# Kernel tuning notes

Measured on AMD Instinct MI355X. Metric: run time of the kernel, lower is better.

Reference implementation:

```python
"""One inference step (1 layer) of a hybrid decoder: parallel gated branches
(short gated convolution, S5 diagonal state-space, cross-attention into 256
memory tokens), merged by per-channel sigmoid gates, one output projection.

Inputs
  x_prompt      (BATCH, SEQ, D_MODEL)        new prompt sequences, positions 0..SEQ-1
  x_sample      (DEC_BATCH, DEC_SEQ, D_MODEL) new tokens at positions PAST_LEN..PAST_LEN+DEC_SEQ-1
  mem_prompt    (BATCH, MEM_LEN, D_MODEL)    memory tokens of the prompt requests
  cache_mem_k   (DEPTH, DEC_BATCH, MEM_LEN, N_HEADS, HEAD_DIM)  memory keys of sample requests
  cache_mem_v   (DEPTH, DEC_BATCH, MEM_LEN, N_HEADS, HEAD_DIM)  memory values of sample requests
  state_conv    (DEPTH, DEC_BATCH, CONV_W-1, E_CONV)  last conv-input rows (C*h)
  state_ssm_re  (DEPTH, DEC_BATCH, N_GROUPS, P_STATE) S5 complex state, real part
  state_ssm_im  (DEPTH, DEC_BATCH, N_GROUPS, P_STATE) S5 complex state, imaginary part
  weights (see setup_inputs)

Returns the tuple
  (y_prompt     (BATCH, SEQ, D_MODEL),
   y_sample     (DEC_BATCH, DEC_SEQ, D_MODEL),
   new_mem_k_prompt   (DEPTH, BATCH, MEM_LEN, N_HEADS, HEAD_DIM),
   new_mem_v_prompt   (DEPTH, BATCH, MEM_LEN, N_HEADS, HEAD_DIM),
   new_conv_prompt    (DEPTH, BATCH, CONV_W-1, E_CONV),
   new_ssm_re_prompt  (DEPTH, BATCH, N_GROUPS, P_STATE),
   new_ssm_im_prompt  (DEPTH, BATCH, N_GROUPS, P_STATE),
   new_conv_sample    (DEPTH, DEC_BATCH, CONV_W-1, E_CONV),
   new_ssm_re_sample  (DEPTH, DEC_BATCH, N_GROUPS, P_STATE),
   new_ssm_im_sample  (DEPTH, DEC_BATCH, N_GROUPS, P_STATE))
"""
import math
import jax, jax.numpy as jnp
from jax import lax
import numpy as np

D_MODEL = 2048
BATCH = 4
SEQ = 2048
DEPTH = 1
DEC_BATCH = 128
DEC_SEQ = 4

E_CONV = D_MODEL // 2
CONV_W = 3
E_SSM = D_MODEL // 2
GROUP = 16
N_GROUPS = E_SSM // GROUP
P_STATE = 64
N_HEADS = 4
HEAD_DIM = D_MODEL // 8
E_ATTN = N_HEADS * HEAD_DIM
MEM_LEN = 256
N_BRANCH = 3
N_IN = 4 * E_CONV + 2 * E_SSM + 2 * E_ATTN + N_BRANCH * D_MODEL
EPS = 1e-6


def _rmsnorm(x, g):
    x32 = x.astype(jnp.float32)
    y = x32 * lax.rsqrt(jnp.mean(x32 * x32, axis=-1, keepdims=True) + EPS)
    return (y * g.astype(jnp.float32)).astype(x.dtype)


def _split_points():
    sizes = [E_CONV, E_CONV, E_CONV, E_CONV, E_SSM, E_SSM, E_ATTN, E_ATTN]
    return list(np.cumsum(sizes))


def _combine(e1, e2):
    a1r, a1i, b1r, b1i = e1
    a2r, a2i, b2r, b2i = e2
    ar = a1r * a2r - a1i * a2i
    ai = a1r * a2i + a1i * a2r
    br = a2r * b1r - a2i * b1i + b2r
    bi = a2r * b1i + a2i * b1r + b2i
    return (ar, ai, br, bi)


def _s5(u, s0_re, s0_im, lam_re, lam_im, log_dt, b_re, b_im, c_re, c_im, d_skip):
    """S5 layer: per group g, s_t = Abar s_{t-1} + Bbar u_t (complex diagonal, ZOH),
    y_t = Re(C s_t) + D * u_t.  u: (B, L, E_SSM); s0: (B, G, P)."""
    bsz, L, _ = u.shape
    u32 = u.astype(jnp.float32).reshape(bsz, L, N_GROUPS, GROUP)
    dt = jnp.exp(log_dt.astype(jnp.float32))[:, None]
    lr = lam_re.astype(jnp.float32)
    li = lam_im.astype(jnp.float32)
    mag = jnp.exp(lr * dt)
    ang = li * dt
    ar = mag * jnp.cos(ang)
    ai = mag * jnp.sin(ang)
    den = lr * lr + li * li
    fr = ((ar - 1.0) * lr + ai * li) / den
    fi = (ai * lr - (ar - 1.0) * li) / den
    br32 = b_re.astype(jnp.float32)
    bi32 = b_im.astype(jnp.float32)
    bbr = fr[..., None] * br32 - fi[..., None] * bi32
    bbi = fr[..., None] * bi32 + fi[..., None] * br32
    xr = jnp.einsum('blgc,gpc->blgp', u32, bbr)
    xi = jnp.einsum('blgc,gpc->blgp', u32, bbi)
    s0r = s0_re.astype(jnp.float32)
    s0i = s0_im.astype(jnp.float32)
    xr = xr.at[:, 0].add(ar * s0r - ai * s0i)
    xi = xi.at[:, 0].add(ar * s0i + ai * s0r)
    a_r = jnp.broadcast_to(ar, xr.shape)
    a_i = jnp.broadcast_to(ai, xr.shape)
    _, _, sr, si = lax.associative_scan(_combine, (a_r, a_i, xr, xi), axis=1)
    y = (jnp.einsum('blgp,gcp->blgc', sr, c_re.astype(jnp.float32))
         - jnp.einsum('blgp,gcp->blgc', si, c_im.astype(jnp.float32)))
    y = y.reshape(bsz, L, E_SSM) + d_skip.astype(jnp.float32) * u32.reshape(bsz, L, E_SSM)
    return y.astype(u.dtype), sr[:, -1], si[:, -1]


def _layer(x, mem_k, mem_v, conv_prev, s_re, s_im, p):
    """One hybrid layer: x (B, L, D_MODEL) -> x + W_out(sum_b gate_b * branch_b)."""
    bsz, L, _ = x.shape
    h = _rmsnorm(x, p['norm_g'])
    proj = h @ p['w_in']
    cb, cc, ch, cz, su, sz, aq, az, gpre = jnp.split(proj, _split_points(), axis=-1)

    v = cc * ch
    pad = jnp.concatenate([conv_prev.astype(v.dtype), v], axis=1)
    w = p['conv_w']
    conv = w[0] * pad[:, :L] + w[1] * pad[:, 1:L + 1] + w[2] * pad[:, 2:L + 2]
    conv_out = (cb * conv * jax.nn.silu(cz)) @ p['w_conv_out']
    new_conv = pad[:, L:]

    ys, new_re, new_im = _s5(su, s_re, s_im, p['lam_re'], p['lam_im'], p['log_dt'],
                             p['b_re'], p['b_im'], p['c_re'], p['c_im'], p['d_skip'])
    ys = jax.nn.gelu(ys * jax.nn.silu(sz))
    ssm_out = (ys @ p['w_glu_a']) * jax.nn.sigmoid(ys @ p['w_glu_b'])

    q = aq.reshape(bsz, L, N_HEADS, HEAD_DIM)
    scores = jnp.einsum('blhd,bmhd->bhlm', q, mem_k).astype(jnp.float32) * (HEAD_DIM ** -0.5)
    probs = jax.nn.softmax(scores, axis=-1).astype(mem_v.dtype)
    o = jnp.einsum('bhlm,bmhd->blhd', probs, mem_v).reshape(bsz, L, E_ATTN)
    attn_out = (o * jax.nn.silu(az)) @ p['w_attn_out']

    g = jax.nn.sigmoid(gpre).reshape(bsz, L, N_BRANCH, D_MODEL)
    merged = g[:, :, 0] * conv_out + g[:, :, 1] * ssm_out + g[:, :, 2] * attn_out
    return x + merged @ p['w_out'], new_conv, new_re, new_im


def setup_inputs(seed: int = 0) -> dict:
    key = jax.random.key(seed)
    ks = jax.random.split(key, 32)
    f = jnp.float32
    nrm = lambda k, shape, s: jax.random.normal(k, shape, f) * s
    lam_im0 = math.pi * jnp.arange(P_STATE, dtype=f)
    return {
        'x_prompt': nrm(ks[0], (BATCH, SEQ, D_MODEL), 1.0),
        'x_sample': nrm(ks[1], (DEC_BATCH, DEC_SEQ, D_MODEL), 1.0),
        'mem_prompt': nrm(ks[2], (BATCH, MEM_LEN, D_MODEL), 1.0),
        'cache_mem_k': nrm(ks[3], (DEPTH, DEC_BATCH, MEM_LEN, N_HEADS, HEAD_DIM), 1.0),
        'cache_mem_v': nrm(ks[4], (DEPTH, DEC_BATCH, MEM_LEN, N_HEADS, HEAD_DIM), 1.0),
        'state_conv': nrm(ks[5], (DEPTH, DEC_BATCH, CONV_W - 1, E_CONV), 0.5),
        'state_ssm_re': nrm(ks[6], (DEPTH, DEC_BATCH, N_GROUPS, P_STATE), 0.5),
        'state_ssm_im': nrm(ks[7], (DEPTH, DEC_BATCH, N_GROUPS, P_STATE), 0.5),
        'norm_g': 1.0 + nrm(ks[8], (DEPTH, D_MODEL), 0.02),
        'mem_norm_g': 1.0 + nrm(ks[9], (DEPTH, D_MODEL), 0.02),
        'w_in': nrm(ks[10], (DEPTH, D_MODEL, N_IN), D_MODEL ** -0.5),
        'conv_w': nrm(ks[11], (DEPTH, CONV_W, E_CONV), CONV_W ** -0.5),
        'w_conv_out': nrm(ks[12], (DEPTH, E_CONV, D_MODEL), E_CONV ** -0.5),
        'ssm_lambda_re': -0.5 + nrm(ks[13], (DEPTH, N_GROUPS, P_STATE), 0.01),
        'ssm_lambda_im': lam_im0 + nrm(ks[14], (DEPTH, N_GROUPS, P_STATE), 0.01),
        'ssm_log_dt': jax.random.uniform(ks[15], (DEPTH, N_GROUPS), f, math.log(1e-3), math.log(1e-1)),
        'ssm_b_re': nrm(ks[16], (DEPTH, N_GROUPS, P_STATE, GROUP), GROUP ** -0.5),
        'ssm_b_im': nrm(ks[17], (DEPTH, N_GROUPS, P_STATE, GROUP), GROUP ** -0.5),
        'ssm_c_re': nrm(ks[18], (DEPTH, N_GROUPS, GROUP, P_STATE), P_STATE ** -0.5),
        'ssm_c_im': nrm(ks[19], (DEPTH, N_GROUPS, GROUP, P_STATE), P_STATE ** -0.5),
        'ssm_d': 1.0 + nrm(ks[20], (DEPTH, E_SSM), 0.1),
        'w_glu_a': nrm(ks[21], (DEPTH, E_SSM, D_MODEL), E_SSM ** -0.5),
        'w_glu_b': nrm(ks[22], (DEPTH, E_SSM, D_MODEL), E_SSM ** -0.5),
        'w_mem_k': nrm(ks[23], (DEPTH, D_MODEL, E_ATTN), D_MODEL ** -0.5),
        'w_mem_v': nrm(ks[24], (DEPTH, D_MODEL, E_ATTN), D_MODEL ** -0.5),
        'w_attn_out': nrm(ks[25], (DEPTH, E_ATTN, D_MODEL), E_ATTN ** -0.5),
        'w_out': nrm(ks[26], (DEPTH, D_MODEL, D_MODEL), D_MODEL ** -0.5),
        'final_norm_g': 1.0 + nrm(ks[27], (D_MODEL,), 0.02),
    }


def reference(x_prompt, x_sample, mem_prompt, cache_mem_k, cache_mem_v, state_conv,
              state_ssm_re, state_ssm_im, norm_g, mem_norm_g, w_in, conv_w, w_conv_out,
              ssm_lambda_re, ssm_lambda_im, ssm_log_dt, ssm_b_re, ssm_b_im, ssm_c_re,
              ssm_c_im, ssm_d, w_glu_a, w_glu_b, w_mem_k, w_mem_v, w_attn_out, w_out,
              final_norm_g):
    xp = x_prompt
    xs = x_sample
    mk_p, mv_p, cv_p, sr_p, si_p = [], [], [], [], []
    cv_s, sr_s, si_s = [], [], []
    for l in range(DEPTH):
        p = {
            'norm_g': norm_g[l], 'w_in': w_in[l], 'conv_w': conv_w[l],
            'w_conv_out': w_conv_out[l], 'lam_re': ssm_lambda_re[l],
            'lam_im': ssm_lambda_im[l], 'log_dt': ssm_log_dt[l], 'b_re': ssm_b_re[l],
            'b_im': ssm_b_im[l], 'c_re': ssm_c_re[l], 'c_im': ssm_c_im[l],
            'd_skip': ssm_d[l], 'w_glu_a': w_glu_a[l], 'w_glu_b': w_glu_b[l],
            'w_attn_out': w_attn_out[l], 'w_out': w_out[l],
        }
        mem_n = _rmsnorm(mem_prompt, mem_norm_g[l])
        mk = (mem_n @ w_mem_k[l]).reshape(BATCH, MEM_LEN, N_HEADS, HEAD_DIM)
        mv = (mem_n @ w_mem_v[l]).reshape(BATCH, MEM_LEN, N_HEADS, HEAD_DIM)
        zc = jnp.zeros((BATCH, CONV_W - 1, E_CONV), xp.dtype)
        zs = jnp.zeros((BATCH, N_GROUPS, P_STATE), jnp.float32)
        xp, ncp, nrp, nip = _layer(xp, mk, mv, zc, zs, zs, p)
        mk_p.append(mk); mv_p.append(mv); cv_p.append(ncp); sr_p.append(nrp); si_p.append(nip)
        xs, ncs, nrs, nis = _layer(xs, cache_mem_k[l], cache_mem_v[l], state_conv[l],
                                   state_ssm_re[l], state_ssm_im[l], p)
        cv_s.append(ncs); sr_s.append(nrs); si_s.append(nis)
    y_prompt = _rmsnorm(xp, final_norm_g)
    y_sample = _rmsnorm(xs, final_norm_g)
    return (y_prompt, y_sample, jnp.stack(mk_p), jnp.stack(mv_p), jnp.stack(cv_p),
            jnp.stack(sr_p), jnp.stack(si_p), jnp.stack(cv_s), jnp.stack(sr_s),
            jnp.stack(si_s))
```

## Files before the change

### kernel.hip

```cpp
#include <hip/hip_runtime.h>
#include <hip/hip_cooperative_groups.h>
#include <cstdio>
namespace cg = cooperative_groups;

#define LAS __attribute__((address_space(3)))
typedef unsigned short bf16_t;
typedef short bf16x8 __attribute__((ext_vector_type(8)));
typedef float f32x4 __attribute__((ext_vector_type(4)));
typedef unsigned u32x4 __attribute__((ext_vector_type(4)));
typedef unsigned u32x2 __attribute__((ext_vector_type(2)));

constexpr int DM = 2048, NPROMPT = 8192, NSAMPLE = 512, MTOK = 8704, NIN = 14336;
constexpr int OFF_CB = 0, OFF_CC = 1024, OFF_CH = 2048, OFF_CZ = 3072, OFF_SU = 4096, OFF_SZ = 5120, OFF_AQ = 6144, OFF_AZ = 7168, OFF_G = 8192;
constexpr int LDS_BYTES = 131072;
constexpr size_t O_Y = 0, O_MK = 17825792, O_MV = 18874368, O_CP = 19922944, O_RP = 19931136, O_IP = 19947520, O_CS = 19963904, O_RS = 20226048, O_IS = 20750336;
constexpr size_t WS_WIN = 0;
constexpr size_t WS_WGB = WS_WIN + (size_t)NIN * DM * 2;
constexpr size_t WS_WGA = WS_WGB + 4194304;
constexpr size_t WS_WC = WS_WGA + 4194304;
constexpr size_t WS_WA = WS_WC + 4194304;
constexpr size_t WS_WO = WS_WA + 4194304;
constexpr size_t WS_WK = WS_WO + 8388608;
constexpr size_t WS_WV = WS_WK + 4194304;
constexpr size_t WS_H = WS_WV + 4194304;
constexpr size_t WS_MEMN = WS_H + (size_t)MTOK * DM * 2;
constexpr size_t WS_PROJ = WS_MEMN + 4194304;
constexpr size_t WS_KB = WS_PROJ + (size_t)MTOK * NIN * 2;
constexpr size_t WS_VT = WS_KB + 2097152;
constexpr size_t WS_YS = WS_VT + 2097152;
constexpr size_t WS_ACONV = WS_YS + (size_t)MTOK * 1024 * 2;
constexpr size_t WS_OATT = WS_ACONV + (size_t)MTOK * 1024 * 2;
constexpr size_t WS_SS = WS_OATT + (size_t)MTOK * 1024 * 2;
constexpr size_t WS_END = WS_SS + (size_t)MTOK * 32 * 4;
constexpr size_t WS_MERGED = WS_WIN, WS_TMP = WS_H;

struct P {
    const float *x_prompt, *x_sample, *mem_prompt, *cache_k, *cache_v, *state_conv, *state_re, *state_im, *norm_g, *mem_norm_g, *w_in, *conv_w, *w_conv_out,
        *lam_re, *lam_im, *log_dt, *b_re, *b_im, *c_re, *c_im, *ssm_d, *w_glu_a, *w_glu_b, *w_mem_k, *w_mem_v, *w_attn_out, *w_out, *final_g;
    float* out; unsigned char* ws;
};

__device__ __forceinline__ unsigned cvt_pk_bf16(float lo, float hi) { unsigned r; asm("v_cvt_pk_bf16_f32 %0, %1, %2" : "=v"(r) : "v"(lo), "v"(hi)); return r; }
__device__ __forceinline__ float bf_lo(unsigned w) { return __uint_as_float(w << 16); }
__device__ __forceinline__ float bf_hi(unsigned w) { return __uint_as_float(w & 0xffff0000u); }
__device__ __forceinline__ float sigmoidf_(float x) { return 1.0f / (1.0f + __expf(-x)); }
__device__ __forceinline__ float siluf_(float x) { return x / (1.0f + __expf(-x)); }
__device__ __forceinline__ float gelu_tanh(float x) { const float u = 1.5957691216057308f * (x + 0.044715f * x * x * x); return x / (1.0f + __expf(-u)); }
__device__ __forceinline__ bf16x8 pack8(const f32x4 a, const f32x4 b) {
    u32x4 w; w.x = cvt_pk_bf16(a[0], a[1]); w.y = cvt_pk_bf16(a[2], a[3]); w.z = cvt_pk_bf16(b[0], b[1]); w.w = cvt_pk_bf16(b[2], b[3]);
    return __builtin_bit_cast(bf16x8, w);
}
__device__ __forceinline__ u32x4 pack8u(const f32x4 a, const f32x4 b) {
    u32x4 w; w.x = cvt_pk_bf16(a[0], a[1]); w.y = cvt_pk_bf16(a[2], a[3]); w.z = cvt_pk_bf16(b[0], b[1]); w.w = cvt_pk_bf16(b[2], b[3]); return w;
}
__device__ __forceinline__ void unpack8(const u32x4 w, float (&f)[8]) {
    f[0] = bf_lo(w.x); f[1] = bf_hi(w.x); f[2] = bf_lo(w.y); f[3] = bf_hi(w.y); f[4] = bf_lo(w.z); f[5] = bf_hi(w.z); f[6] = bf_lo(w.w); f[7] = bf_hi(w.w);
}
__device__ __forceinline__ int otid() { int t = threadIdx.x; asm volatile("" : "+v"(t)); return t; }
#define MFMA16(a, b, c) __builtin_amdgcn_mfma_f32_16x16x32_bf16((a), (b), (c), 0, 0, 0)

namespace pg8 {
constexpr int BM = 256, BK = 64, HALF = 128, HTB = HALF * BK * 2, STAGE_BYTES = 8 * HTB;
__device__ __forceinline__ int lds_byte(int r, int c) { const int st = (r >> 4) * 2 + (c >> 5), rr = r & 15, cc = c & 31, ob = rr * 64 + cc * 2; return st * 1024 + (ob ^ (((ob >> 9) & 1) << 5)); }
__device__ __forceinline__ void stage_rc(int b, int& R, int& C) { const int st = b / 1024, sb = b % 1024, swz = sb ^ (((sb >> 9) & 1) << 5); R = (st >> 1) * 16 + swz / 64; C = (st & 1) * 32 + (swz % 64) / 2; }
__device__ __forceinline__ int perm32(int rho) { const int n = rho >> 4, i = rho & 15; return 8 * (i >> 2) + 4 * n + (i & 3); }
struct Unit { const char* a; const char* b; int pm, pn, kind; };

template <class Sched, class Epi>
__device__ __forceinline__ void gemm_phase(LAS unsigned char* lds, const int K, const Sched& S, const Epi& E) {
    const int tid = otid(), wid = __builtin_amdgcn_readfirstlane(tid >> 6), lane = tid & 63, wr = wid >> 2, wc = wid & 3, fr = lane & 15, fq = lane >> 4;
    const int nt = K / BK;
    unsigned voffA[2], voffB[2];
#pragma unroll
    for (int i = 0; i < 2; ++i) { int R, C; stage_rc(tid * 16 + i * 8192, R, C); const int Rb = (R & ~31) + perm32(R & 31);
        voffA[i] = (unsigned)(R * K + C) * 2u; voffB[i] = (unsigned)(Rb * K + C) * 2u; }
    const size_t kstep = (size_t)(BK * 2);
    const size_t hstep = (size_t)HALF * K * 2;
    const unsigned ldsw = (unsigned)wid * 1024u;
    const int aoff = lds_byte(wr * 64 + fr, fq * 8), boff = lds_byte(wc * 32 + fr, fq * 8);
#define PG8_SA(b, h) (((b) * 2 + (h)) * HTB)
#define PG8_SB(b, h) ((4 + (b) * 2 + (h)) * HTB)
#define PG8_STAGE(bufoff, gbase, voff) do { _Pragma("unroll") for (int _i = 0; _i < 2; ++_i) \
        __builtin_amdgcn_global_load_lds((const unsigned*)((const char*)(gbase) + (voff)[_i]), (LAS unsigned*)(lds + (bufoff) + ldsw + _i * 8192), 16, 0, 0); } while (0)
#define PG8_LDA(dst, b, h) do { _Pragma("unroll") for (int m = 0; m < 4; ++m) _Pragma("unroll") for (int k = 0; k < 2; ++k) dst[m][k] = *(const LAS bf16x8*)(lds + PG8_SA(b, h) + aoff + m * 2048 + k * 1024); } while (0)
#define PG8_LDB(dst, b, h) do { _Pragma("unroll") for (int n = 0; n < 2; ++n) _Pragma("unroll") for (int k = 0; k < 2; ++k) dst[n][k] = *(const LAS bf16x8*)(lds + PG8_SB(b, h) + boff + n * 2048 + k * 1024); } while (0)
#define PG8_MMA(ai, bj, At, Bt) do { __builtin_amdgcn_s_setprio(1); _Pragma("unroll") for (int m = 0; m < 4; ++m) _Pragma("unroll") for (int n = 0; n < 2; ++n) _Pragma("unroll") for (int k = 0; k < 2; ++k) \
        acc[ai][bj][m][n] = __builtin_amdgcn_mfma_f32_16x16x32_bf16(Bt[n][k], At[m][k], acc[ai][bj][m][n], 0, 0, 0); __builtin_amdgcn_s_setprio(0); } while (0)
#define PG8_WAIT_V(n) asm volatile("s_waitcnt vmcnt(" #n ")" ::: "memory")
#define PG8_WAIT_L(n) asm volatile("s_waitcnt lgkmcnt(" #n ")" ::: "memory")
#define PG8_BAR __builtin_amdgcn_s_barrier()
#define PG8_SCHED __builtin_amdgcn_sched_barrier(0)
    Unit cur, nxt; int ui = 0;
    if (!S.next(0, cur)) return;
    f32x4 acc[2][2][4][2];
#pragma unroll
    for (int a = 0; a < 2; ++a)
#pragma unroll
        for (int b = 0; b < 2; ++b)
#pragma unroll
            for (int m = 0; m < 4; ++m)
#pragma unroll
                for (int n = 0; n < 2; ++n) acc[a][b][m][n] = (f32x4){0.f, 0.f, 0.f, 0.f};
    bf16x8 At[4][2], B0[2][2], B1[2][2];
    const char* cA = cur.a; const char* cB = cur.b;
    PG8_STAGE(PG8_SB(0, 0), cB, voffB); PG8_STAGE(PG8_SA(0, 0), cA, voffA); PG8_STAGE(PG8_SB(0, 1), cB + hstep, voffB); PG8_STAGE(PG8_SA(0, 1), cA + hstep, voffA);
    if (wr == 1) PG8_BAR;
    PG8_WAIT_V(4); PG8_BAR;
    PG8_STAGE(PG8_SB(1, 0), cB + kstep, voffB); PG8_STAGE(PG8_SA(1, 0), cA + kstep, voffA); PG8_STAGE(PG8_SB(1, 1), cB + hstep + kstep, voffB);
    PG8_WAIT_V(6); PG8_BAR;
    for (;;) {
        const bool has_next = S.next(ui + 1, nxt);
        const char* nA = has_next ? nxt.a : cA; const char* nB = has_next ? nxt.b : cB;
        for (int t = 0; t < nt; t += 2) {
            const bool last = (t == nt - 2);
            const char* a1 = cA + (size_t)(t + 1) * kstep;
            const char* a2 = last ? nA : cA + (size_t)(t + 2) * kstep; const char* b2 = last ? nB : cB + (size_t)(t + 2) * kstep;
            const char* a3 = a2 + kstep; const char* b3 = b2 + kstep;
// ... 19 lines not shown
        if (!keep) {
#pragma unroll
            for (int a = 0; a < 2; ++a)
#pragma unroll
                for (int b = 0; b < 2; ++b)
#pragma unroll
                    for (int m = 0; m < 4; ++m)
#pragma unroll
                        for (int n = 0; n < 2; ++n) acc[a][b][m][n] = (f32x4){0.f, 0.f, 0.f, 0.f};
        }
        cur = nxt; cA = nA; cB = nB; ++ui;
    }
    PG8_WAIT_V(0);
    if (wr == 0) PG8_BAR;
    PG8_BAR;
#undef PG8_SA
#undef PG8_SB
#undef PG8_STAGE
#undef PG8_LDA
#undef PG8_LDB
#undef PG8_MMA
#undef PG8_WAIT_V
#undef PG8_WAIT_L
#undef PG8_BAR
#undef PG8_SCHED
}
}
using pg8::Unit;

struct Sched1 {
    const char *H, *WIN, *MEMN, *WK, *WV; int G, c;
    __device__ __forceinline__ bool next(int i, Unit& u) const {
        const int L = i * G + c; if (L >= 1936) return false;
        if (L < 1904) {
            const int nM = 34, nN = 56, nwg = 1904, NX = 8, WGM = 8;
            int wgid = L; { const int q = nwg / NX, r = nwg % NX, xcd = wgid % NX, off = wgid / NX; wgid = (xcd < r ? xcd * (q + 1) : r * (q + 1) + (xcd - r) * q) + off; }
            const int nig = WGM * nN, gid = wgid / nig, fm = gid * WGM, gsz = (nM - fm) < WGM ? (nM - fm) : WGM;
            u.pm = fm + ((wgid % nig) % gsz); u.pn = (wgid % nig) / gsz; u.kind = 0;
            u.a = H + (size_t)u.pm * 1048576; u.b = WIN + (size_t)u.pn * 1048576;
        } else if (L < 1920) { const int j = L - 1904; u.pm = j >> 2; u.pn = j & 3; u.kind = 1; u.a = MEMN + (size_t)u.pm * 1048576; u.b = WK + (size_t)u.pn * 1048576; }
        else { const int j = L - 1920; u.pm = j >> 2; u.pn = j & 3; u.kind = 2; u.a = WV + (size_t)u.pm * 1048576; u.b = MEMN + (size_t)u.pn * 1048576; }
        return true;
    }
};
struct Epi1 {
    bf16_t* PROJ; float* outK; bf16_t* KB; float* outV; bf16_t* VT;
    __device__ __forceinline__ bool operator()(f32x4 (&acc)[2][2][4][2], const Unit& u, int wr, int wc, int fr, int fq) const {
        const int r0 = u.pm * 256 + wr * 64 + fr, c0 = u.pn * 256 + wc * 32 + 8 * fq;
        if (u.kind == 0) {
#pragma unroll
            for (int ai = 0; ai < 2; ++ai)
#pragma unroll
                for (int m = 0; m < 4; ++m) { bf16_t* rowp = PROJ + (size_t)(r0 + ai * 128 + m * 16) * NIN + c0;
#pragma unroll
                    for (int bj = 0; bj < 2; ++bj) *(u32x4*)(rowp + bj * 128) = pack8u(acc[ai][bj][m][0], acc[ai][bj][m][1]); }
        } else if (u.kind == 1) {
#pragma unroll
            for (int ai = 0; ai < 2; ++ai)
#pragma unroll
                for (int m = 0; m < 4; ++m) { const size_t off = (size_t)(r0 + ai * 128 + m * 16) * 1024 + c0;
#pragma unroll
                    for (int bj = 0; bj < 2; ++bj) { *(f32x4*)(outK + off + bj * 128) = acc[ai][bj][m][0]; *(f32x4*)(outK + off + bj * 128 + 4) = acc[ai][bj][m][1];
                        *(u32x4*)(KB + off + bj * 128) = pack8u(acc[ai][bj][m][0], acc[ai][bj][m][1]); } }
        } else {
            const int h = u.pm, b = u.pn;
#pragma unroll
            for (int ai = 0; ai < 2; ++ai)
#pragma unroll
                for (int m = 0; m < 4; ++m) { const int d = wr * 64 + fr + ai * 128 + m * 16;
#pragma unroll
                    for (int bj = 0; bj < 2; ++bj) { const int key0 = wc * 32 + 8 * fq + bj * 128;
                        *(u32x4*)(VT + ((size_t)((b * 4 + h) * 256 + d)) * 256 + key0) = pack8u(acc[ai][bj][m][0], acc[ai][bj][m][1]);
                        float* fp = outV + ((size_t)(b * 256 + key0)) * 1024 + h * 256 + d;
#pragma unroll
                        for (int e = 0; e < 4; ++e) { fp[(size_t)e * 1024] = acc[ai][bj][m][0][e]; fp[(size_t)(e + 4) * 1024] = acc[ai][bj][m][1][e]; } } }
        }
        return false;
    }
};

struct Sched2 {
    const char* ws; int G, c;
    __device__ __forceinline__ bool next(int i, Unit& u) const {
        const int ti = i >> 2, sub = i & 3, L = ti * G + c; if (L >= 272) return false;
        u.pm = L >> 3; u.pn = L & 7; u.kind = sub;
        const int ia = sub > 1 ? sub - 1 : 0;
        u.a = ws + WS_YS + (size_t)ia * ((size_t)MTOK * 1024 * 2) + (size_t)u.pm * 524288;
        u.b = ws + WS_WGB + (size_t)sub * 4194304 + (size_t)u.pn * 524288;
        return true;
    }
};
__device__ __forceinline__ float gate_e(float p) { return __expf(-fmaxf(p, -60.0f)); }
struct Epi2 {
    const bf16_t* PROJ; bf16_t* TMP; bf16_t* MERGED;
    __device__ __forceinline__ bool operator()(f32x4 (&acc)[2][2][4][2], const Unit& u, int wr, int wc, int fr, int fq) const {
        const int r0 = u.pm * 256 + wr * 64 + fr, c0 = u.pn * 256 + wc * 32 + 8 * fq;
        const int kind = u.kind;
#pragma unroll
        for (int ai = 0; ai < 2; ++ai)
#pragma unroll
            for (int m = 0; m < 4; ++m) {
                const size_t row = (size_t)(r0 + ai * 128 + m * 16);
                const bf16_t* pr = PROJ + row * NIN + OFF_G + c0;
#pragma unroll
                for (int bj = 0; bj < 2; ++bj) {
                    f32x4& v0 = acc[ai][bj][m][0]; f32x4& v1 = acc[ai][bj][m][1];
                    const size_t o = row * 2048 + c0 + bj * 128;
                    if (kind == 0) {
                        float g1[8]; unpack8(*(const u32x4*)(pr + 2048 + bj * 128), g1);
                        f32x4 t0, t1;
#pragma unroll
                        for (int e = 0; e < 4; ++e) { t0[e] = sigmoidf_(g1[e]) * sigmoidf_(v0[e]); t1[e] = sigmoidf_(g1[e + 4]) * sigmoidf_(v1[e]); }
                        *(u32x4*)(TMP + o) = pack8u(t0, t1);
                    } else if (kind == 1) {
                        float tt[8], p0[8]; unpack8(*(const u32x4*)(TMP + o), tt); unpack8(*(const u32x4*)(pr + bj * 128), p0);
#pragma unroll
                        for (int e = 0; e < 4; ++e) { v0[e] *= tt[e] * (1.0f + gate_e(p0[e])); v1[e] *= tt[e + 4] * (1.0f + gate_e(p0[e + 4])); }
                    } else if (kind == 2) {
                        float p0[8], p2[8]; unpack8(*(const u32x4*)(pr + bj * 128), p0); unpack8(*(const u32x4*)(pr + 4096 + bj * 128), p2);
#pragma unroll
                        for (int e = 0; e < 4; ++e) { v0[e] *= (1.0f + gate_e(p2[e])) / (1.0f + gate_e(p0[e])); v1[e] *= (1.0f + gate_e(p2[e + 4])) / (1.0f + gate_e(p0[e + 4])); }
                    } else {
                        float p2[8]; unpack8(*(const u32x4*)(pr + 4096 + bj * 128), p2);
                        f32x4 t0, t1;
#pragma unroll
                        for (int e = 0; e < 4; ++e) { t0[e] = v0[e] / (1.0f + gate_e(p2[e])); t1[e] = v1[e] / (1.0f + gate_e(p2[e + 4])); }
                        *(u32x4*)(MERGED + o) = pack8u(t0, t1);
                    }
                }
                asm volatile("" ::: "memory");
            }
        return kind == 1 || kind == 2;
    }
};

struct Sched3 {
    const char *MERGED, *WO; int G, c;
    __device__ __forceinline__ bool next(int i, Unit& u) const {
        const int L = i * G + c; if (L >= 272) return false;
        u.pm = L >> 3; u.pn = L & 7; u.kind = 0; u.a = MERGED + (size_t)u.pm * 1048576; u.b = WO + (size_t)u.pn * 1048576; return true;
    }
};
struct Epi3 {
    const float* xp; const float* xs; float* out; float* ss;
    __device__ __forceinline__ bool operator()(f32x4 (&acc)[2][2][4][2], const Unit& u, int wr, int wc, int fr, int fq) const {
        const int r0 = u.pm * 256 + wr * 64 + fr, c0 = u.pn * 256 + wc * 32 + 8 * fq;
#pragma unroll
        for (int ai = 0; ai < 2; ++ai)
#pragma unroll
            for (int m = 0; m < 4; ++m) {
                const int row = r0 + ai * 128 + m * 16;
                const float* xr = (row < NPROMPT ? xp + (size_t)row * DM : xs + (size_t)(row - NPROMPT) * DM) + c0;
                float* o = out + (size_t)row * DM + c0; float s = 0.f;
#pragma unroll
                for (int bj = 0; bj < 2; ++bj)
#pragma unroll
                    for (int n = 0; n < 2; ++n) { const f32x4 v = *(const f32x4*)(xr + bj * 128 + 4 * n) + acc[ai][bj][m][n]; *(f32x4*)(o + bj * 128 + 4 * n) = v;
                        s += (v[0] * v[0] + v[1] * v[1]) + (v[2] * v[2] + v[3] * v[3]); }
                s += __shfl_xor(s, 16); s += __shfl_xor(s, 32);
                if (fq == 0) ss[(size_t)row * 32 + u.pn * 4 + wc] = s;
            }
        return false;
    }
};

__device__ __forceinline__ void transpose_mat(const float* __restrict__ src, int K, int N, bf16_t* __restrict__ dst, LAS float* tile) {
    const int tid = otid(); const int tk = K / 64, tn = N / 64, ntile = tk * tn;
    const int r = tid >> 3, c8 = (tid & 7) * 8;
    for (int t = blockIdx.x; t < ntile; t += gridDim.x) {
        const int k0 = (t / tn) * 64, n0 = (t % tn) * 64;
        const float* s = src + (size_t)(k0 + r) * N + n0 + c8;
        const f32x4 v0 = *(const f32x4*)s, v1 = *(const f32x4*)(s + 4);
#pragma unroll
        for (int e = 0; e < 4; ++e) { tile[r * 65 + c8 + e] = v0[e]; tile[r * 65 + c8 + 4 + e] = v1[e]; }
        __syncthreads();
        f32x4 a, b;
#pragma unroll
        for (int e = 0; e < 4; ++e) { a[e] = tile[(c8 + e) * 65 + r]; b[e] = tile[(c8 + 4 + e) * 65 + r]; }
        *(u32x4*)(dst + (size_t)(n0 + r) * K + k0 + c8) = pack8u(a, b);
        __syncthreads();
    }
}
__device__ __forceinline__ void phase0(const P& p, LAS unsigned char* lds) {
    unsigned char* ws = p.ws; LAS float* tile = (LAS float*)lds;
    transpose_mat(p.w_in, 2048, NIN, (bf16_t*)(ws + WS_WIN), tile);
    transpose_mat(p.w_conv_out, 1024, 2048, (bf16_t*)(ws + WS_WC), tile);
    transpose_mat(p.w_attn_out, 1024, 2048, (bf16_t*)(ws + WS_WA), tile);
    transpose_mat(p.w_glu_a, 1024, 2048, (bf16_t*)(ws + WS_WGA), tile);
    transpose_mat(p.w_glu_b, 1024, 2048, (bf16_t*)(ws + WS_WGB), tile);
    transpose_mat(p.w_out, 2048, 2048, (bf16_t*)(ws + WS_WO), tile);
    transpose_mat(p.w_mem_k, 2048, 1024, (bf16_t*)(ws + WS_WK), tile);
    transpose_mat(p.w_mem_v, 2048, 1024, (bf16_t*)(ws + WS_WV), tile);
    const int t0 = otid(); const int lane = t0 & 63, gw = blockIdx.x * 8 + (t0 >> 6), nw = gridDim.x * 8;
    for (int row = gw; row < MTOK + 1024; row += nw) {
        const float* src; const float* g; bf16_t* dst;
        if (row < NPROMPT) { src = p.x_prompt + (size_t)row * DM; g = p.norm_g; dst = (bf16_t*)(ws + WS_H) + (size_t)row * DM; }
        else if (row < MTOK) { src = p.x_sample + (size_t)(row - NPROMPT) * DM; g = p.norm_g; dst = (bf16_t*)(ws + WS_H) + (size_t)row * DM; }
        else { src = p.mem_prompt + (size_t)(row - MTOK) * DM; g = p.mem_norm_g; dst = (bf16_t*)(ws + WS_MEMN) + (size_t)(row - MTOK) * DM; }
        f32x4 v[8]; float s = 0.f;
#pragma unroll
        for (int i = 0; i < 8; ++i) { v[i] = *(const f32x4*)(src + 4 * (lane + 64 * i)); s += (v[i][0] * v[i][0] + v[i][1] * v[i][1]) + (v[i][2] * v[i][2] + v[i][3] * v[i][3]); }
#pragma unroll
        for (int o = 32; o >= 1; o >>= 1) s += __shfl_xor(s, o);
        const float rstd = 1.0f / sqrtf(s * (1.0f / 2048.0f) + 1e-6f);
#pragma unroll
        for (int i = 0; i < 8; ++i) { const f32x4 gv = *(const f32x4*)(g + 4 * (lane + 64 * i));
            u32x2 w; w.x = cvt_pk_bf16(v[i][0] * rstd * gv[0], v[i][1] * rstd * gv[1]); w.y = cvt_pk_bf16(v[i][2] * rstd * gv[2], v[i][3] * rstd * gv[3]);
            *(u32x2*)(dst + 4 * (lane + 64 * i)) = w; }
    }
}

__device__ __forceinline__ void conv_phase(const P& p) {
    const bf16_t* PROJ = (const bf16_t*)(p.ws + WS_PROJ); bf16_t* ACONV = (bf16_t*)(p.ws + WS_ACONV);
    const int NTASK = 131072 + 16384;
    for (int task = blockIdx.x * 512 + otid(); task < NTASK; task += gridDim.x * 512) {
        int cgp, r0, len; bool prompt = task < 131072; int bs = 0;
        if (prompt) { cgp = task & 127; r0 = (task >> 7) * 8; len = 8; }
        else { const int ts = task - 131072; cgp = ts & 127; bs = ts >> 7; r0 = NPROMPT + 4 * bs; len = 4; }
        const int c0 = cgp * 8;
        float w0[8], w1[8], w2[8], vm2[8], vm1[8];
        { const f32x4 a0 = *(const f32x4*)(p.conv_w + c0), a1 = *(const f32x4*)(p.conv_w + c0 + 4), b0 = *(const f32x4*)(p.conv_w + 1024 + c0), b1 = *(const f32x4*)(p.conv_w + 1024 + c0 + 4),
              d0 = *(const f32x4*)(p.conv_w + 2048 + c0), d1 = *(const f32x4*)(p.conv_w + 2048 + c0 + 4);
#pragma unroll
          for (int e = 0; e < 4; ++e) { w0[e] = a0[e]; w0[e + 4] = a1[e]; w1[e] = b0[e]; w1[e + 4] = b1[e]; w2[e] = d0[e]; w2[e + 4] = d1[e]; } }
        if (prompt) {
            if ((r0 & 2047) == 0) {
#pragma unroll
                for (int e = 0; e < 8; ++e) { vm2[e] = 0.f; vm1[e] = 0.f; }
            } else {
                float a[8], b[8];
                unpack8(*(const u32x4*)(PROJ + (size_t)(r0 - 2) * NIN + OFF_CC + c0), a); unpack8(*(const u32x4*)(PROJ + (size_t)(r0 - 2) * NIN + OFF_CH + c0), b);
#pragma unroll
                for (int e = 0; e < 8; ++e) vm2[e] = a[e] * b[e];
                unpack8(*(const u32x4*)(PROJ + (size_t)(r0 - 1) * NIN + OFF_CC + c0), a); unpack8(*(const u32x4*)(PROJ + (size_t)(r0 - 1) * NIN + OFF_CH + c0), b);
#pragma unroll
                for (int e = 0; e < 8; ++e) vm1[e] = a[e] * b[e];
            }
        } else {
            const float* sc = p.state_conv + (size_t)bs * 2048 + c0;
            const f32x4 a0 = *(const f32x4*)sc, a1 = *(const f32x4*)(sc + 4), b0 = *(const f32x4*)(sc + 1024), b1 = *(const f32x4*)(sc + 1028);
#pragma unroll
            for (int e = 0; e < 4; ++e) { vm2[e] = a0[e]; vm2[e + 4] = a1[e]; vm1[e] = b0[e]; vm1[e + 4] = b1[e]; }
        }
        for (int i = 0; i < len; ++i) {
            const size_t row = (size_t)(r0 + i);
            const bf16_t* pr = PROJ + row * NIN + c0;
            float cb[8], cc[8], ch[8], cz[8], v[8];
            unpack8(*(const u32x4*)(pr + OFF_CB), cb); unpack8(*(const u32x4*)(pr + OFF_CC), cc); unpack8(*(const u32x4*)(pr + OFF_CH), ch); unpack8(*(const u32x4*)(pr + OFF_CZ), cz);
            f32x4 o0, o1;
#pragma unroll
            for (int e = 0; e < 8; ++e) { v[e] = cc[e] * ch[e]; const float cv = w0[e] * vm2[e] + w1[e] * vm1[e] + w2[e] * v[e]; const float r = cb[e] * cv * siluf_(cz[e]);
                if (e < 4) o0[e] = r; else o1[e - 4] = r; vm2[e] = vm1[e]; vm1[e] = v[e]; }
            *(u32x4*)(ACONV + row * 1024 + c0) = pack8u(o0, o1);
            float* dst = nullptr;
            if (prompt) { const int pos = (r0 + i) & 2047; if (pos >= 2046) dst = p.out + O_CP + ((size_t)((r0 + i) >> 11) * 2 + (pos - 2046)) * 1024 + c0; }
            else if (i >= 2) dst = p.out + O_CS + ((size_t)bs * 2 + (i - 2)) * 1024 + c0;
            if (dst) { *(f32x4*)dst = (f32x4){v[0], v[1], v[2], v[3]}; *(f32x4*)(dst + 4) = (f32x4){v[4], v[5], v[6], v[7]}; }
        }
    }
}

__device__ __forceinline__ void s5_steps4(const bf16_t* PROJ, bf16_t* YS, const size_t row0, const int g, const int g4, const bool Y,
                                          const bf16x8 (&bre)[4], const bf16x8 (&bim)[4], const bf16x8 (&cf)[4], const float (&ar)[16], const float (&ai)[16], const f32x4 dsk,
                                          float (&sr)[16], float (&si)[16]) {
    bf16x8 U[4]; u32x2 u4[4], z4[4];
    const bf16_t* base = PROJ + row0 * NIN + g * 16;
#pragma unroll
    for (int i = 0; i < 4; ++i) {
        U[i] = *(const bf16x8*)(base + (size_t)i * NIN + OFF_SU + 8 * (g4 & 1));
        u4[i] = *(const u32x2*)(base + (size_t)i * NIN + OFF_SU + 4 * g4); z4[i] = *(const u32x2*)(base + (size_t)i * NIN + OFF_SZ + 4 * g4);
    }
    const f32x4 zero4 = (f32x4){0.f, 0.f, 0.f, 0.f};
#pragma unroll
    for (int i = 0; i < 4; ++i) {
#pragma unroll
// ... 190 lines not shown
    const bf16_t* qp = PROJ + qrow * NIN + OFF_AQ + h * 256 + 8 * g4;
    bf16x8 qf[8];
#pragma unroll
    for (int ks = 0; ks < 8; ++ks) qf[ks] = *(const bf16x8*)(qp + 32 * ks);
#pragma unroll
    for (int kblk = 0; kblk < 2; ++kblk) {
        const int key = 32 * w + 16 * kblk + cl; const float* kr = kbase + (size_t)key * 1024 + 8 * g4;
        f32x4 ka[8], kc[8];
#pragma unroll
        for (int ks = 0; ks < 8; ++ks) { ka[ks] = *(const f32x4*)(kr + 32 * ks); kc[ks] = *(const f32x4*)(kr + 32 * ks + 4); }
        f32x4 s = (f32x4){0.f, 0.f, 0.f, 0.f};
#pragma unroll
        for (int ks = 0; ks < 8; ++ks) s = MFMA16(pack8(ka[ks], kc[ks]), qf[ks], s);
        if (cl < 4) *(LAS f32x4*)(sc + cl * 256 + 32 * w + 16 * kblk + 4 * g4) = s;
    }
    f32x4 vv[32];
#pragma unroll
    for (int i = 0; i < 32; ++i) vv[i] = *(const f32x4*)(vbase + (size_t)(32 * w + i) * 1024 + 4 * lane);
    __syncthreads();
    if (w == 0) {
#pragma unroll
        for (int q = 0; q < 4; ++q) {
            f32x4 v = *(LAS f32x4*)(sc + q * 256 + 4 * lane);
            float mx = fmaxf(fmaxf(v[0], v[1]), fmaxf(v[2], v[3]));
#pragma unroll
            for (int o = 32; o >= 1; o >>= 1) mx = fmaxf(mx, __shfl_xor(mx, o));
            float sum = 0.f;
#pragma unroll
            for (int e = 0; e < 4; ++e) { v[e] = __expf((v[e] - mx) * 0.0625f); sum += v[e]; }
#pragma unroll
            for (int o = 32; o >= 1; o >>= 1) sum += __shfl_xor(sum, o);
            const float inv = 1.0f / sum;
            *(LAS f32x4*)(sc + q * 256 + 4 * lane) = v * inv;
        }
    }
    __syncthreads();
    f32x4 o[4];
#pragma unroll
    for (int q = 0; q < 4; ++q) o[q] = (f32x4){0.f, 0.f, 0.f, 0.f};
#pragma unroll
    for (int ii = 0; ii < 8; ++ii)
#pragma unroll
        for (int q = 0; q < 4; ++q) { const f32x4 pv = *(LAS f32x4*)(sc + q * 256 + 32 * w + 4 * ii);
            o[q] += pv[0] * vv[4 * ii] + pv[1] * vv[4 * ii + 1] + pv[2] * vv[4 * ii + 2] + pv[3] * vv[4 * ii + 3]; }
#pragma unroll
    for (int q = 0; q < 4; ++q) *(LAS f32x4*)(po + (w * 4 + q) * 256 + 4 * lane) = o[q];
    __syncthreads();
    {
        const int q = tid >> 7, d = (tid & 127) * 2; float a0 = 0.f, a1 = 0.f;
#pragma unroll
        for (int ww = 0; ww < 8; ++ww) { a0 += po[(ww * 4 + q) * 256 + d]; a1 += po[(ww * 4 + q) * 256 + d + 1]; }
        const size_t row = (size_t)NPROMPT + 4 * b + q;
        const unsigned az = *(const unsigned*)(PROJ + row * NIN + OFF_AZ + h * 256 + d);
        *(unsigned*)(OATT + row * 1024 + h * 256 + d) = cvt_pk_bf16(a0 * siluf_(bf_lo(az)), a1 * siluf_(bf_hi(az)));
    }
    __syncthreads();
}

__device__ __forceinline__ void phase5(const P& p) {
    const float* ss = (const float*)(p.ws + WS_SS);
    const int t0 = otid(); const int lane = t0 & 63, gw = blockIdx.x * 8 + (t0 >> 6), nw = gridDim.x * 8;
    for (int row = gw; row < MTOK; row += nw) {
        float s = ss[(size_t)row * 32 + (lane & 31)];
#pragma unroll
        for (int o = 16; o >= 1; o >>= 1) s += __shfl_xor(s, o);
        const float rstd = 1.0f / sqrtf(s * (1.0f / 2048.0f) + 1e-6f);
        float* xr = p.out + (size_t)row * DM;
#pragma unroll
        for (int i = 0; i < 8; ++i) { const f32x4 v = *(const f32x4*)(xr + 4 * (lane + 64 * i)), gv = *(const f32x4*)(p.final_g + 4 * (lane + 64 * i));
            *(f32x4*)(xr + 4 * (lane + 64 * i)) = v * rstd * gv; }
    }
}

__global__ void __launch_bounds__(512, 2) mega_fwd(P p) {
    extern __shared__ __attribute__((aligned(16))) unsigned char shm[];
    LAS unsigned char* lds = (LAS unsigned char*)shm;
    cg::grid_group grid = cg::this_grid();
    unsigned char* ws = p.ws;
    const int G = gridDim.x, c = blockIdx.x;

#ifndef PHMASK
#define PHMASK 0xffff
#endif
    if (PHMASK & 1) phase0(p, lds);
    grid.sync();

    if (PHMASK & 2) {
        Sched1 S{(const char*)(ws + WS_H), (const char*)(ws + WS_WIN), (const char*)(ws + WS_MEMN), (const char*)(ws + WS_WK), (const char*)(ws + WS_WV), G, c};
        Epi1 E{(bf16_t*)(ws + WS_PROJ), p.out + O_MK, (bf16_t*)(ws + WS_KB), p.out + O_MV, (bf16_t*)(ws + WS_VT)};
        pg8::gemm_phase(lds, 2048, S, E);
    }
    grid.sync();

    {
        if (PHMASK & 4) for (int u = c; u < 512; u += G) attn_sample_unit(p, u, lds);
        if (PHMASK & 8) for (int u = c; u < 320; u += G) s5_unit(p, u, lds);
        if (PHMASK & 16) for (int u = c; u < 256; u += G) attn_prompt_unit(p, u, lds);
        if (PHMASK & 32) conv_phase(p);
    }
    grid.sync();

    if (PHMASK & 64) {
        Sched2 S{(const char*)ws, G, c};
        Epi2 E{(const bf16_t*)(ws + WS_PROJ), (bf16_t*)(ws + WS_TMP), (bf16_t*)(ws + WS_MERGED)};
        pg8::gemm_phase(lds, 1024, S, E);
    }
    grid.sync();

    if (PHMASK & 128) {
        Sched3 S{(const char*)(ws + WS_MERGED), (const char*)(ws + WS_WO), G, c};
        Epi3 E{p.x_prompt, p.x_sample, p.out + O_Y, (float*)(ws + WS_SS)};
        pg8::gemm_phase(lds, 2048, S, E);
    }
    grid.sync();

    if (PHMASK & 256) phase5(p);
}

extern "C" void kernel_launch(void* const* d_in, const int* in_sizes, int n_in, void* d_out, int out_size, void* d_ws, size_t ws_size, hipStream_t stream) {
    static int grid = 0;
    if (grid == 0) {
        int dev = 0, cus = 0, per_cu = 0;
        hipGetDevice(&dev);
        hipDeviceGetAttribute(&cus, hipDeviceAttributeMultiprocessorCount, dev);
        if (hipFuncSetAttribute((const void*)mega_fwd, hipFuncAttributeMaxDynamicSharedMemorySize, LDS_BYTES) != hipSuccess) fprintf(stderr, "kernel_launch: hipFuncSetAttribute failed\n");
        if (hipOccupancyMaxActiveBlocksPerMultiprocessor(&per_cu, (const void*)mega_fwd, 512, LDS_BYTES) != hipSuccess || per_cu < 1) per_cu = 1;
        (void)hipGetLastError();
        grid = cus * per_cu;
        if (ws_size < WS_END) fprintf(stderr, "kernel_launch: workspace too small (%zu < %zu)\n", ws_size, (size_t)WS_END);
    }
    P p{};
    const float** pp = (const float**)&p;
    for (int i = 0; i < 28; ++i) pp[i] = (const float*)d_in[i];
    p.out = (float*)d_out; p.ws = (unsigned char*)d_ws;
    void* args[] = {&p};
    hipError_t e = hipLaunchCooperativeKernel((const void*)mega_fwd, dim3(grid), dim3(512), args, LDS_BYTES, stream);
    if (e != hipSuccess) fprintf(stderr, "cooperative launch failed: %s (grid %d)\n", hipGetErrorString(e), grid);
}
```

Baseline: 1.396 ms.

## Split GLU/conv/attn output GEMMs into independent tiles with separate merge pass

Reworks phase 4. Before, each output tile ran four K-chained GEMM sub-units whose epilogues applied gates to the accumulator. Now the GLU a/b weights are interleaved so one wider GEMM gives both halves and the GLU product in its epilogue, while the conv and attention output projections are separate GEMMs writing bf16. A new grid-wide merge pass applies the sigmoid gates and sums the branches into MERGED. Weight transposes now use 64x256 tiles in a single flattened loop, and the attention-sample units are split across even and odd blocks to balance load. This adds an extra grid sync and more workspace traffic in exchange for independent tiles and better parallelism. REPMASK repetition hooks are also added for timing experiments.

New measurement: 1.189 ms. 14.9% less time.

```diff
diff --git a/kernel.hip b/kernel.hip
--- a/kernel.hip
+++ b/kernel.hip
@@ -15,9 +15,8 @@
 constexpr int LDS_BYTES = 131072;
 constexpr size_t O_Y = 0, O_MK = 17825792, O_MV = 18874368, O_CP = 19922944, O_RP = 19931136, O_IP = 19947520, O_CS = 19963904, O_RS = 20226048, O_IS = 20750336;
 constexpr size_t WS_WIN = 0;
-constexpr size_t WS_WGB = WS_WIN + (size_t)NIN * DM * 2;
-constexpr size_t WS_WGA = WS_WGB + 4194304;
-constexpr size_t WS_WC = WS_WGA + 4194304;
+constexpr size_t WS_WG = WS_WIN + (size_t)NIN * DM * 2;
+constexpr size_t WS_WC = WS_WG + 8388608;
 constexpr size_t WS_WA = WS_WC + 4194304;
 constexpr size_t WS_WO = WS_WA + 4194304;
 constexpr size_t WS_WK = WS_WO + 8388608;
@@ -31,8 +30,11 @@
 constexpr size_t WS_ACONV = WS_YS + (size_t)MTOK * 1024 * 2;
 constexpr size_t WS_OATT = WS_ACONV + (size_t)MTOK * 1024 * 2;
 constexpr size_t WS_SS = WS_OATT + (size_t)MTOK * 1024 * 2;
-constexpr size_t WS_END = WS_SS + (size_t)MTOK * 32 * 4;
-constexpr size_t WS_MERGED = WS_WIN, WS_TMP = WS_H;
+constexpr size_t WS_GLU = WS_SS + (size_t)MTOK * 32 * 4;
+constexpr size_t WS_MERGED = WS_GLU + (size_t)MTOK * DM * 2;
+constexpr size_t WS_END = WS_MERGED + (size_t)MTOK * DM * 2;
+constexpr size_t WS_CONVO = WS_H, WS_ATTO = WS_WIN;
+static_assert(WS_END <= 536870912, "workspace");
 
 struct P {
     const float *x_prompt, *x_sample, *mem_prompt, *cache_k, *cache_v, *state_conv, *state_re, *state_im, *norm_g, *mem_norm_g, *w_in, *conv_w, *w_conv_out,
@@ -218,57 +220,56 @@
 struct Sched2 {
     const char* ws; int G, c;
     __device__ __forceinline__ bool next(int i, Unit& u) const {
-        const int ti = i >> 2, sub = i & 3, L = ti * G + c; if (L >= 272) return false;
-        u.pm = L >> 3; u.pn = L & 7; u.kind = sub;
-        const int ia = sub > 1 ? sub - 1 : 0;
-        u.a = ws + WS_YS + (size_t)ia * ((size_t)MTOK * 1024 * 2) + (size_t)u.pm * 524288;
-        u.b = ws + WS_WGB + (size_t)sub * 4194304 + (size_t)u.pn * 524288;
+        const int L = i * G + c; if (L >= 1088) return false;
+        if (L < 544) { u.pm = L >> 4; u.pn = L & 15; u.kind = 0; u.a = ws + WS_YS + (size_t)u.pm * 524288; u.b = ws + WS_WG + (size_t)u.pn * 524288; }
+        else { const int j = L - 544, k = j >= 272 ? 1 : 0, jj = j - 272 * k; u.pm = jj >> 3; u.pn = jj & 7; u.kind = 1 + k;
+            u.a = ws + WS_ACONV + (size_t)k * ((size_t)MTOK * 1024 * 2) + (size_t)u.pm * 524288; u.b = ws + WS_WC + (size_t)k * 4194304 + (size_t)u.pn * 524288; }
         return true;
     }
 };
-__device__ __forceinline__ float gate_e(float p) { return __expf(-fmaxf(p, -60.0f)); }
 struct Epi2 {
-    const bf16_t* PROJ; bf16_t* TMP; bf16_t* MERGED;
+    bf16_t* GLU; bf16_t* CONVO; bf16_t* ATTO;
     __device__ __forceinline__ bool operator()(f32x4 (&acc)[2][2][4][2], const Unit& u, int wr, int wc, int fr, int fq) const {
-        const int r0 = u.pm * 256 + wr * 64 + fr, c0 = u.pn * 256 + wc * 32 + 8 * fq;
-        const int kind = u.kind;
-#pragma unroll
-        for (int ai = 0; ai < 2; ++ai)
-#pragma unroll
-            for (int m = 0; m < 4; ++m) {
-                const size_t row = (size_t)(r0 + ai * 128 + m * 16);
-                const bf16_t* pr = PROJ + row * NIN + OFF_G + c0;
-#pragma unroll
-                for (int bj = 0; bj < 2; ++bj) {
-                    f32x4& v0 = acc[ai][bj][m][0]; f32x4& v1 = acc[ai][bj][m][1];
-                    const size_t o = row * 2048 + c0 + bj * 128;
-                    if (kind == 0) {
-                        float g1[8]; unpack8(*(const u32x4*)(pr + 2048 + bj * 128), g1);
-                        f32x4 t0, t1;
-#pragma unroll
-                        for (int e = 0; e < 4; ++e) { t0[e] = sigmoidf_(g1[e]) * sigmoidf_(v0[e]); t1[e] = sigmoidf_(g1[e + 4]) * sigmoidf_(v1[e]); }
-                        *(u32x4*)(TMP + o) = pack8u(t0, t1);
-                    } else if (kind == 1) {
-                        float tt[8], p0[8]; unpack8(*(const u32x4*)(TMP + o), tt); unpack8(*(const u32x4*)(pr + bj * 128), p0);
-#pragma unroll
-                        for (int e = 0; e < 4; ++e) { v0[e] *= tt[e] * (1.0f + gate_e(p0[e])); v1[e] *= tt[e + 4] * (1.0f + gate_e(p0[e + 4])); }
-                    } else if (kind == 2) {
-                        float p0[8], p2[8]; unpack8(*(const u32x4*)(pr + bj * 128), p0); unpack8(*(const u32x4*)(pr + 4096 + bj * 128), p2);
-#pragma unroll
-                        for (int e = 0; e < 4; ++e) { v0[e] *= (1.0f + gate_e(p2[e])) / (1.0f + gate_e(p0[e])); v1[e] *= (1.0f + gate_e(p2[e + 4])) / (1.0f + gate_e(p0[e + 4])); }
-                    } else {
-                        float p2[8]; unpack8(*(const u32x4*)(pr + 4096 + bj * 128), p2);
-                        f32x4 t0, t1;
-#pragma unroll
-                        for (int e = 0; e < 4; ++e) { t0[e] = v0[e] / (1.0f + gate_e(p2[e])); t1[e] = v1[e] / (1.0f + gate_e(p2[e + 4])); }
-                        *(u32x4*)(MERGED + o) = pack8u(t0, t1);
-                    }
+        const int r0 = u.pm * 256 + wr * 64 + fr;
+        if (u.kind == 0) {
+            const int c0 = u.pn * 128 + wc * 32 + 8 * fq;
+#pragma unroll
+            for (int ai = 0; ai < 2; ++ai)
+#pragma unroll
+                for (int m = 0; m < 4; ++m) {
+                    f32x4 t0, t1;
+#pragma unroll
+                    for (int e = 0; e < 4; ++e) { t0[e] = acc[ai][0][m][0][e] * sigmoidf_(acc[ai][1][m][0][e]); t1[e] = acc[ai][0][m][1][e] * sigmoidf_(acc[ai][1][m][1][e]); }
+                    *(u32x4*)(GLU + (size_t)(r0 + ai * 128 + m * 16) * 2048 + c0) = pack8u(t0, t1);
                 }
-                asm volatile("" ::: "memory");
-            }
-        return kind == 1 || kind == 2;
+        } else {
+            bf16_t* O = u.kind == 1 ? CONVO : ATTO; const int c0 = u.pn * 256 + wc * 32 + 8 * fq;
+#pragma unroll
+            for (int ai = 0; ai < 2; ++ai)
+#pragma unroll
+                for (int m = 0; m < 4; ++m) { bf16_t* rowp = O + (size_t)(r0 + ai * 128 + m * 16) * 2048 + c0;
+#pragma unroll
+                    for (int bj = 0; bj < 2; ++bj) *(u32x4*)(rowp + bj * 128) = pack8u(acc[ai][bj][m][0], acc[ai][bj][m][1]); }
+        }
+        return false;
     }
 };
+__device__ __forceinline__ void merge_phase(const P& p) {
+    const bf16_t* PROJ = (const bf16_t*)(p.ws + WS_PROJ); const bf16_t* GLU = (const bf16_t*)(p.ws + WS_GLU); const bf16_t* CONVO = (const bf16_t*)(p.ws + WS_CONVO);
+    const bf16_t* ATTO = (const bf16_t*)(p.ws + WS_ATTO); bf16_t* MERGED = (bf16_t*)(p.ws + WS_MERGED);
+    const int NT = MTOK * 256;
+    for (int t = blockIdx.x * 512 + otid(); t < NT; t += gridDim.x * 512) {
+        const size_t row = (size_t)(t >> 8); const int c0 = (t & 255) * 8;
+        const bf16_t* pr = PROJ + row * NIN + OFF_G + c0; const size_t o = row * 2048 + c0;
+        float g0[8], g1[8], g2[8], cv[8], gl[8], at[8];
+        unpack8(*(const u32x4*)pr, g0); unpack8(*(const u32x4*)(pr + 2048), g1); unpack8(*(const u32x4*)(pr + 4096), g2);
+        unpack8(*(const u32x4*)(CONVO + o), cv); unpack8(*(const u32x4*)(GLU + o), gl); unpack8(*(const u32x4*)(ATTO + o), at);
+        f32x4 m0, m1;
+#pragma unroll
+        for (int e = 0; e < 8; ++e) { const float v = sigmoidf_(g0[e]) * cv[e] + sigmoidf_(g1[e]) * gl[e] + sigmoidf_(g2[e]) * at[e]; if (e < 4) m0[e] = v; else m1[e - 4] = v; }
+        *(u32x4*)(MERGED + o) = pack8u(m0, m1);
+    }
+}
 
 struct Sched3 {
     const char *MERGED, *WO; int G, c;
@@ -300,33 +301,42 @@
     }
 };
 
-__device__ __forceinline__ void transpose_mat(const float* __restrict__ src, int K, int N, bf16_t* __restrict__ dst, LAS float* tile) {
-    const int tid = otid(); const int tk = K / 64, tn = N / 64, ntile = tk * tn;
+__device__ __forceinline__ void transpose_tile(const float* __restrict__ src, const int K, const int N, bf16_t* __restrict__ dst, const int mode, const int t, LAS float* tile) {
+    const int tid = otid(); const int tn = N / 256;
     const int r = tid >> 3, c8 = (tid & 7) * 8;
-    for (int t = blockIdx.x; t < ntile; t += gridDim.x) {
-        const int k0 = (t / tn) * 64, n0 = (t % tn) * 64;
-        const float* s = src + (size_t)(k0 + r) * N + n0 + c8;
-        const f32x4 v0 = *(const f32x4*)s, v1 = *(const f32x4*)(s + 4);
-#pragma unroll
-        for (int e = 0; e < 4; ++e) { tile[r * 65 + c8 + e] = v0[e]; tile[r * 65 + c8 + 4 + e] = v1[e]; }
-        __syncthreads();
+    const int k0 = (t / tn) * 64, n0 = (t % tn) * 256;
+    const float* s = src + (size_t)(k0 + r) * N + n0 + c8;
+    f32x4 v[8];
+#pragma unroll
+    for (int j = 0; j < 4; ++j) { v[2 * j] = *(const f32x4*)(s + j * 64); v[2 * j + 1] = *(const f32x4*)(s + j * 64 + 4); }
+#pragma unroll
+    for (int j = 0; j < 4; ++j)
+#pragma unroll
+        for (int e = 0; e < 4; ++e) { tile[j * 4160 + r * 65 + c8 + e] = v[2 * j][e]; tile[j * 4160 + r * 65 + c8 + 4 + e] = v[2 * j + 1][e]; }
+    __syncthreads();
+#pragma unroll
+    for (int j = 0; j < 4; ++j) {
         f32x4 a, b;
 #pragma unroll
-        for (int e = 0; e < 4; ++e) { a[e] = tile[(c8 + e) * 65 + r]; b[e] = tile[(c8 + 4 + e) * 65 + r]; }
-        *(u32x4*)(dst + (size_t)(n0 + r) * K + k0 + c8) = pack8u(a, b);
-        __syncthreads();
-    }
+        for (int e = 0; e < 4; ++e) { a[e] = tile[j * 4160 + (c8 + e) * 65 + r]; b[e] = tile[j * 4160 + (c8 + 4 + e) * 65 + r]; }
+        const int n = n0 + j * 64 + r;
+        const int row = mode == 0 ? n : ((n >> 7) * 256 + (mode - 1) * 128 + (n & 127));
+        *(u32x4*)(dst + (size_t)row * K + k0 + c8) = pack8u(a, b);
+    }
+    __syncthreads();
 }
 __device__ __forceinline__ void phase0(const P& p, LAS unsigned char* lds) {
     unsigned char* ws = p.ws; LAS float* tile = (LAS float*)lds;
-    transpose_mat(p.w_in, 2048, NIN, (bf16_t*)(ws + WS_WIN), tile);
-    transpose_mat(p.w_conv_out, 1024, 2048, (bf16_t*)(ws + WS_WC), tile);
-    transpose_mat(p.w_attn_out, 1024, 2048, (bf16_t*)(ws + WS_WA), tile);
-    transpose_mat(p.w_glu_a, 1024, 2048, (bf16_t*)(ws + WS_WGA), tile);
-    transpose_mat(p.w_glu_b, 1024, 2048, (bf16_t*)(ws + WS_WGB), tile);
-    transpose_mat(p.w_out, 2048, 2048, (bf16_t*)(ws + WS_WO), tile);
-    transpose_mat(p.w_mem_k, 2048, 1024, (bf16_t*)(ws + WS_WK), tile);
-    transpose_mat(p.w_mem_v, 2048, 1024, (bf16_t*)(ws + WS_WV), tile);
+    for (int t = blockIdx.x; t < 1792; t += gridDim.x) transpose_tile(p.w_in, 2048, NIN, (bf16_t*)(ws + WS_WIN), 0, t, tile);
+    for (int t = blockIdx.x; t < 1024; t += gridDim.x) {
+        if (t < 128) transpose_tile(p.w_conv_out, 1024, 2048, (bf16_t*)(ws + WS_WC), 0, t, tile);
+        else if (t < 256) transpose_tile(p.w_attn_out, 1024, 2048, (bf16_t*)(ws + WS_WA), 0, t - 128, tile);
+        else if (t < 384) transpose_tile(p.w_glu_a, 1024, 2048, (bf16_t*)(ws + WS_WG), 1, t - 256, tile);
+        else if (t < 512) transpose_tile(p.w_glu_b, 1024, 2048, (bf16_t*)(ws + WS_WG), 2, t - 384, tile);
+        else if (t < 768) transpose_tile(p.w_out, 2048, 2048, (bf16_t*)(ws + WS_WO), 0, t - 512, tile);
+        else if (t < 896) transpose_tile(p.w_mem_k, 2048, 1024, (bf16_t*)(ws + WS_WK), 0, t - 768, tile);
+        else transpose_tile(p.w_mem_v, 2048, 1024, (bf16_t*)(ws + WS_WV), 0, t - 896, tile);
+    }
     const int t0 = otid(); const int lane = t0 & 63, gw = blockIdx.x * 8 + (t0 >> 6), nw = gridDim.x * 8;
     for (int row = gw; row < MTOK + 1024; row += nw) {
         const float* src; const float* g; bf16_t* dst;
@@ -683,32 +693,40 @@
 #ifndef PHMASK
 #define PHMASK 0xffff
 #endif
-    if (PHMASK & 1) phase0(p, lds);
+#ifndef REPMASK
+#define REPMASK 0
+#endif
+#define NREP(bit) ((REPMASK & (bit)) ? 2 : 1)
+    for (int rep = 0; rep < NREP(1); ++rep) if (PHMASK & 1) phase0(p, lds);
     grid.sync();
 
-    if (PHMASK & 2) {
+    for (int rep = 0; rep < NREP(2); ++rep) if (PHMASK & 2) {
         Sched1 S{(const char*)(ws + WS_H), (const char*)(ws + WS_WIN), (const char*)(ws + WS_MEMN), (const char*)(ws + WS_WK), (const char*)(ws + WS_WV), G, c};
         Epi1 E{(bf16_t*)(ws + WS_PROJ), p.out + O_MK, (bf16_t*)(ws + WS_KB), p.out + O_MV, (bf16_t*)(ws + WS_VT)};
         pg8::gemm_phase(lds, 2048, S, E);
     }
     grid.sync();
 
-    {
-        if (PHMASK & 4) for (int u = c; u < 512; u += G) attn_sample_unit(p, u, lds);
-        if (PHMASK & 8) for (int u = c; u < 320; u += G) s5_unit(p, u, lds);
-        if (PHMASK & 16) for (int u = c; u < 256; u += G) attn_prompt_unit(p, u, lds);
-        if (PHMASK & 32) conv_phase(p);
+    for (int rep = 0; rep < NREP(4); ++rep) {
+        if ((c & 1) == 0) for (int u = c; u < 512; u += G) attn_sample_unit(p, u, lds);
+        for (int u = c; u < 320; u += G) s5_unit(p, u, lds);
+        for (int u = c; u < 256; u += G) attn_prompt_unit(p, u, lds);
+        conv_phase(p);
+        if ((c & 1) != 0) for (int u = c; u < 512; u += G) attn_sample_unit(p, u, lds);
     }
     grid.sync();
 
-    if (PHMASK & 64) {
+    for (int rep = 0; rep < NREP(8); ++rep) if (PHMASK & 64) {
         Sched2 S{(const char*)ws, G, c};
-        Epi2 E{(const bf16_t*)(ws + WS_PROJ), (bf16_t*)(ws + WS_TMP), (bf16_t*)(ws + WS_MERGED)};
+        Epi2 E{(bf16_t*)(ws + WS_GLU), (bf16_t*)(ws + WS_CONVO), (bf16_t*)(ws + WS_ATTO)};
         pg8::gemm_phase(lds, 1024, S, E);
     }
     grid.sync();
 
-    if (PHMASK & 128) {
+    for (int rep = 0; rep < NREP(32); ++rep) merge_phase(p);
+    grid.sync();
+
+    for (int rep = 0; rep < NREP(16); ++rep) if (PHMASK & 128) {
         Sched3 S{(const char*)(ws + WS_MERGED), (const char*)(ws + WS_WO), G, c};
         Epi3 E{p.x_prompt, p.x_sample, p.out + O_Y, (float*)(ws + WS_SS)};
         pg8::gemm_phase(lds, 2048, S, E);
```
